# Performance work log

Measured on AMD Instinct MI355X. Metric: run time of the kernel, lower is better.

Reference implementation:

```python
"""Hybrid bidirectional encoder trunk (2 layers) applied to two request groups with shared weights.

Each layer: x += W_out( sigmoid(m_A) * HGRN2(xn) + sigmoid(m_B) * GLA(xn) ),  xn = RMSNorm(x)
            x += W_down( relu(W_up RMSNorm(x))^2 )
followed by one final RMSNorm. 16 learned meta tokens are prepended before layer 0 and dropped at the end.

Inputs:  x_prompt (BATCH, SEQ, D_MODEL), x_sample (DEC_BATCH, DEC_SEQ, D_MODEL), weights.
Outputs: (y_prompt (BATCH, SEQ, D_MODEL), y_sample (DEC_BATCH, DEC_SEQ, D_MODEL)).
"""
import jax, jax.numpy as jnp
from jax import lax
import numpy as np

D_MODEL = 1024
BATCH = 1
SEQ = 16384
DEPTH = 2
DEC_BATCH = 4
DEC_SEQ = 4096

N_META = 16
CHUNK = 64
A_HEADS = 8
A_DK = 128
A_DV = D_MODEL // A_HEADS
A_K = A_HEADS * A_DK
A_V = A_HEADS * A_DV
B_HEADS = 4
B_DK = D_MODEL // 2 // B_HEADS
B_DV = D_MODEL // B_HEADS
B_K = B_HEADS * B_DK
B_V = B_HEADS * B_DV
B_RANK = 16
GATE_TEMP = 16.0
D_FF = 4 * D_MODEL
EPS = 1e-6
LB_FLOOR = 1e-30
SPLITS = (A_K, A_K, A_K, A_V, A_V, B_K, B_K, B_V, 2 * B_RANK, B_V, D_MODEL, D_MODEL)
PROJ_DIM = 3 * A_K + 2 * A_V + 2 * B_K + 2 * B_V + 2 * B_RANK + 2 * D_MODEL


def rms_norm(x, gain):
    xf = x.astype(jnp.float32)
    y = xf * lax.rsqrt(jnp.mean(xf * xf, axis=-1, keepdims=True) + EPS)
    return (y * gain.astype(jnp.float32)).astype(x.dtype)


def split_heads(t, n_heads):
    b, l, _ = t.shape
    return t.reshape(b, l, n_heads, -1).transpose(0, 2, 1, 3)


def merge_heads(t):
    b, h, l, d = t.shape
    return t.transpose(0, 2, 1, 3).reshape(b, l, h * d)


def chunk_gla(q, k, v, logg):
    """Chunkwise gated linear recurrence S_t = diag(g_t) S_{t-1} + k_t v_t^T, o_t = S_t^T q_t.
    q, k, logg: [B,H,L,dk]; v: [B,H,L,dv]; logg <= 0. Sequence is zero-padded at the front to a
    multiple of CHUNK (padded keys/values are zero, padded decays are 1)."""
    out_dtype = v.dtype
    b, h, l, dk = q.shape
    dv = v.shape[-1]
    pad = (-l) % CHUNK
    padw = ((0, 0), (0, 0), (pad, 0), (0, 0))
    q, k, v, logg = [jnp.pad(t.astype(jnp.float32), padw) for t in (q, k, v, logg)]
    n = (l + pad) // CHUNK

    def to_chunks(t):
        return t.reshape(b, h, n, CHUNK, t.shape[-1]).transpose(2, 0, 1, 3, 4)

    qc, kc, vc = to_chunks(q), to_chunks(k), to_chunks(v)
    bc = jnp.cumsum(to_chunks(logg), axis=-2)
    causal = jnp.tril(jnp.ones((CHUNK, CHUNK), dtype=bool))[:, :, None]

    def step(state, inp):
        qi, ki, vi, bi = inp
        o = jnp.einsum('bhik,bhkv->bhiv', qi * jnp.exp(bi), state)
        diff = bi[:, :, :, None, :] - bi[:, :, None, :, :]
        dec = jnp.where(causal, jnp.exp(jnp.where(causal, diff, 0.0)), 0.0)
        scores = jnp.einsum('bhik,bhjk,bhijk->bhij', qi, ki, dec)
        o = o + jnp.einsum('bhij,bhjv->bhiv', scores, vi)
        b_last = bi[:, :, -1, :]
        state = jnp.exp(b_last)[..., None] * state + jnp.einsum(
            'bhjk,bhjv->bhkv', ki * jnp.exp(b_last[:, :, None, :] - bi), vi)
        return state, o

    s0 = jnp.zeros((b, h, dk, dv), jnp.float32)
    _, o = lax.scan(step, s0, (qc, kc, vc, bc))
    o = o.transpose(1, 2, 0, 3, 4).reshape(b, h, n * CHUNK, dv)[:, :, pad:]
    return o.astype(out_dtype)


def bidir_gla(q, k_fwd, k_bwd, v, lg_fwd, lg_bwd):
    """Forward scan + backward scan (separate decays / keys) summed."""
    rev = lambda t: jnp.flip(t, axis=2)
    fwd = chunk_gla(q, k_fwd, v, lg_fwd)
    bwd = rev(chunk_gla(rev(q), rev(k_bwd), rev(v), rev(lg_bwd)))
    return fwd + bwd


def gated_head_norm(o, gain, gate):
    """Per-head RMSNorm of the readout, learned gain, swish output gate. o: [B,H,L,dv]."""
    of = o.astype(jnp.float32)
    of = of * lax.rsqrt(jnp.mean(of * of, axis=-1, keepdims=True) + EPS)
    y = merge_heads(of) * gain.astype(jnp.float32) * jax.nn.silu(gate.astype(jnp.float32))
    return y.astype(gate.dtype)


def hgrn2_log_forget(z, lb):
    """log f = log(lb + (1 - lb) * sigmoid(z)), in float32 (lb floored inside the log)."""
    return jnp.logaddexp(jnp.log(jnp.maximum(lb, LB_FLOOR)),
                         jnp.log1p(-lb) + jax.nn.log_sigmoid(z.astype(jnp.float32)))


def layer_lower_bounds(lb_logits):
    """HGRN2 lower bounds: softmax over layers, cumulative sum, shifted so layer 0 has lb = 0."""
    p = jax.nn.softmax(lb_logits.astype(jnp.float32), axis=0)
    return jnp.cumsum(p, axis=0) - p[0:1]


def mixer(xn, w_in, lb, w_gate, b_gate, norm_a, norm_b, w_out):
    p = jnp.einsum('bld,dp->blp', xn, w_in)
    cuts = [int(c) for c in np.cumsum(SPLITS)[:-1]]
    (q_a, zf_fwd, zf_bwd, i_a, g_a,
     q_g, k_g, v_g, r_g, g_g, m_a, m_b) = jnp.split(p, cuts, axis=-1)

    lf_fwd = hgrn2_log_forget(zf_fwd, lb[0])
    lf_bwd = hgrn2_log_forget(zf_bwd, lb[1])
    k_fwd = -jnp.expm1(lf_fwd)
    k_bwd = -jnp.expm1(lf_bwd)
    o_a = bidir_gla(split_heads(q_a, A_HEADS), split_heads(k_fwd, A_HEADS), split_heads(k_bwd, A_HEADS),
                    split_heads(i_a, A_HEADS), split_heads(lf_fwd, A_HEADS), split_heads(lf_bwd, A_HEADS))
    y_a = gated_head_norm(o_a, norm_a, g_a)

    r_fwd, r_bwd = jnp.split(r_g, 2, axis=-1)
    lg_fwd = jax.nn.log_sigmoid((r_fwd @ w_gate[0] + b_gate[0]).astype(jnp.float32)) / GATE_TEMP
    lg_bwd = jax.nn.log_sigmoid((r_bwd @ w_gate[1] + b_gate[1]).astype(jnp.float32)) / GATE_TEMP
    qh = split_heads(q_g, B_HEADS) * (B_DK ** -0.5)
    kh = split_heads(k_g, B_HEADS)
    o_b = bidir_gla(qh, kh, kh, split_heads(v_g, B_HEADS),
                    split_heads(lg_fwd, B_HEADS), split_heads(lg_bwd, B_HEADS))
    y_b = gated_head_norm(o_b, norm_b, g_g)

    u = jax.nn.sigmoid(m_a) * y_a + jax.nn.sigmoid(m_b) * y_b
    return jnp.einsum('bld,de->ble', u, w_out)


def trunk(x, meta_tokens, attn_norm, w_in, lb_logits, w_gate, b_gate, norm_a, norm_b,
          w_out, mlp_norm, w_up, w_down, final_norm):
    b = x.shape[0]
    meta = jnp.broadcast_to(meta_tokens[None].astype(x.dtype), (b, N_META, x.shape[-1]))
    h = jnp.concatenate([meta, x], axis=1)
    lbs = layer_lower_bounds(lb_logits)
    for l in range(DEPTH):
        h = h + mixer(rms_norm(h, attn_norm[l]), w_in[l], lbs[l], w_gate[l], b_gate[l],
                      norm_a[l], norm_b[l], w_out[l])
        hn = rms_norm(h, mlp_norm[l])
        h = h + jnp.einsum('blf,fd->bld', jnp.square(jax.nn.relu(jnp.einsum('bld,df->blf', hn, w_up[l]))), w_down[l])
    h = rms_norm(h, final_norm)
    return h[:, N_META:]


def setup_inputs(seed: int = 0) -> dict:
    key = jax.random.key(seed)
    ks = jax.random.split(key, 16)
    f32 = jnp.float32
    nrm = lambda k, s: jax.random.normal(k, s, f32)
    return {
        "x_prompt": nrm(ks[0], (BATCH, SEQ, D_MODEL)),
        "x_sample": nrm(ks[1], (DEC_BATCH, DEC_SEQ, D_MODEL)),
        "meta_tokens": nrm(ks[2], (N_META, D_MODEL)),
        "attn_norm": 1.0 + 0.02 * nrm(ks[3], (DEPTH, D_MODEL)),
        "w_in": nrm(ks[4], (DEPTH, D_MODEL, PROJ_DIM)) * D_MODEL ** -0.5,
        "lb_logits": 0.5 * nrm(ks[5], (DEPTH, 2, A_K)),
        "w_gate": nrm(ks[6], (DEPTH, 2, B_RANK, B_K)) * B_RANK ** -0.5,
        "b_gate": 0.1 * nrm(ks[7], (DEPTH, 2, B_K)),
        "norm_a": 1.0 + 0.02 * nrm(ks[8], (DEPTH, A_V)),
        "norm_b": 1.0 + 0.02 * nrm(ks[9], (DEPTH, B_V)),
        "w_out": nrm(ks[10], (DEPTH, D_MODEL, D_MODEL)) * D_MODEL ** -0.5,
        "mlp_norm": 1.0 + 0.02 * nrm(ks[11], (DEPTH, D_MODEL)),
        "w_up": nrm(ks[12], (DEPTH, D_MODEL, D_FF)) * D_MODEL ** -0.5,
        "w_down": nrm(ks[13], (DEPTH, D_FF, D_MODEL)) * D_FF ** -0.5,
        "final_norm": 1.0 + 0.02 * nrm(ks[14], (D_MODEL,)),
    }


def reference(x_prompt, x_sample, meta_tokens, attn_norm, w_in, lb_logits, w_gate, b_gate,
              norm_a, norm_b, w_out, mlp_norm, w_up, w_down, final_norm):
    y_prompt = trunk(x_prompt, meta_tokens, attn_norm, w_in, lb_logits, w_gate, b_gate,
                     norm_a, norm_b, w_out, mlp_norm, w_up, w_down, final_norm)
    y_sample = trunk(x_sample, meta_tokens, attn_norm, w_in, lb_logits, w_gate, b_gate,
                     norm_a, norm_b, w_out, mlp_norm, w_up, w_down, final_norm)
    return (y_prompt, y_sample)
```

## Files before the change

### kernel.hip

```cpp
#include <hip/hip_runtime.h>
#include <hip/hip_cooperative_groups.h>
#include <stdint.h>
#include <stdio.h>
namespace cg = cooperative_groups;

typedef __attribute__((ext_vector_type(8))) short bf16x8;
typedef __attribute__((ext_vector_type(4))) float f32x4;
typedef unsigned short bf16_t;
typedef uint32_t u32x4 __attribute__((ext_vector_type(4)));
typedef uint32_t u32x2 __attribute__((ext_vector_type(2)));
typedef float fl4 __attribute__((ext_vector_type(4)));
#define MK4(a,b,c,d) ((u32x4){(uint32_t)(a),(uint32_t)(b),(uint32_t)(c),(uint32_t)(d)})
#define MK2(a,b) ((u32x2){(uint32_t)(a),(uint32_t)(b)})
#define MKF4(a,b,c,d) ((fl4){(a),(b),(c),(d)})

#define NTOKG 16384
#define MROWS 16512
#define MTILES 129
#define LSTRIDE 20185088
#define WOFF_A 0
#define WOFF_B (4096 * 1024)
#define WOFF_G (6400 * 1024)
#define WOFF_O (10496 * 1024)
#define WOFF_U (11520 * 1024)
#define WOFF_D (15616 * 1024)
#define LDS_BYTES 80896
#define NPHASES 48

struct Params {
  const float* x[2];
  const float* meta;
  const float* attn_norm;
  const float* w_in;
  const float* lb_logits;
  const float* w_gate;
  const float* b_gate;
  const float* norm_a;
  const float* norm_b;
  const float* w_out;
  const float* mlp_norm;
  const float* w_up;
  const float* w_down;
  const float* final_norm;
  float* out;
  bf16_t* W;
  bf16_t* X;
  bf16_t* R;
  bf16_t* O;
  bf16_t* HB;
  bf16_t* ST;
  float* GD;
  float* hmeta;
  unsigned* bar;
};

__device__ __forceinline__ uint32_t pack2(float a, float b) {
  uint32_t r;
  asm("v_cvt_pk_bf16_f32 %0, %1, %2" : "=v"(r) : "v"(a), "v"(b));
  return r;
}
__device__ __forceinline__ bf16_t f2bf(float f) { return (bf16_t)(pack2(f, f) & 0xffffu); }
__device__ __forceinline__ int opaque_tid(char* smem) {
  int lane;
  asm volatile("v_mbcnt_lo_u32_b32 %0, -1, 0\n\tv_mbcnt_hi_u32_b32 %0, -1, %0" : "=v"(lane));
  int* cnt = (int*)(smem + LDS_BYTES);
  int w = 0;
  if (lane == 0) w = atomicAdd(cnt, 1);
  w = __builtin_amdgcn_readfirstlane(w) & 3;
  __syncthreads();
  return w * 64 + lane;
}
__device__ __forceinline__ int opaque_bid() { int b = blockIdx.x; asm volatile("" : "+s"(b)); return b; }
template <int M>
__device__ __forceinline__ float shx(float v, int lane) {
  if (M < 32) return __builtin_bit_cast(float, __builtin_amdgcn_ds_swizzle(__builtin_bit_cast(int, v), 0x1f | (M << 10)));
  return __builtin_bit_cast(float, __builtin_amdgcn_ds_bpermute((lane ^ M) << 2, __builtin_bit_cast(int, v)));
}
__device__ __forceinline__ float bf2f(bf16_t b) { return __uint_as_float(((uint32_t)b) << 16); }
__device__ __forceinline__ size_t tiled_off(size_t row, int col, int K) {
  return (((row >> 7) * (size_t)(K >> 5) + (size_t)(col >> 5)) * 128 + (row & 127)) * 32 + (size_t)(col & 31);
}
__device__ __forceinline__ float sigmoidf_(float x) { return __builtin_amdgcn_rcpf(1.f + __builtin_amdgcn_exp2f(x * -1.4426950408889634f)); }

__device__ __forceinline__ int w_in_col(int R, float& scale) {
  scale = 1.f;
  if (R < 4096) return R;
  if (R < 6400) {
    int n = R - 4096;
    if (n >= 2080) return -1;
    if (n < 512) scale = 0.08838834764831845f;
    return 5120 + n;
  }
  int n = R - 6400;
  int tt = n >> 8, wv = n & 255;
  int wn = wv >> 7, nl = wv & 127;
  int qd = nl >> 5, ni = (nl >> 2) & 7, r = nl & 3;
  int grp = ni >> 2, seg = ni & 3;
  int ucol = tt * 64 + wn * 32 + qd * 8 + grp * 4 + r;
  int base = seg == 0 ? 4096 : seg == 1 ? 8224 : seg == 2 ? 7200 : 9248;
  return base + ucol;
}

__device__ __forceinline__ void phase_init(const Params& p, char* smem) {
  const int t = opaque_tid(smem);
  const int bid_ = opaque_bid();
  for (int idx = bid_ * 256 + t; idx < 2 * 128 * 256; idx += gridDim.x * 256) {
    int g = idx / (128 * 256), r = (idx / 256) % 128, c4 = idx % 256;
    int nvalid = g == 0 ? 16 : 64;
    fl4 v = MKF4(0.f, 0.f, 0.f, 0.f);
    if (r < nvalid) v = *(const fl4*)(p.meta + (size_t)(r & 15) * 1024 + c4 * 4);
    *(fl4*)(p.hmeta + ((size_t)g * 128 + r) * 1024 + c4 * 4) = v;
  }
  float* tile = (float*)smem;
  const int per_layer = 3904 + 1024;
  for (int id = bid_; id < 2 * per_layer; id += gridDim.x) {
    int l = id / per_layer, r = id % per_layer;
    const float* src; int ld; const float* gain = nullptr; int K, n0, k0;
    bf16_t* dst;
    int kind;
    int cbase = 0;
    if (r < 3904) {
      int rt = r >> 4, kt = r & 15;
      n0 = rt * 64; k0 = kt * 64; K = 1024;
      dst = p.W + (size_t)l * LSTRIDE;
      if (n0 < 10496) { kind = 0; src = p.w_in + (size_t)l * 1024 * 10272; ld = 10272; gain = p.attn_norm + l * 1024; }
      else if (n0 < 11520) { kind = 1; src = p.w_out + (size_t)l * 1024 * 1024; ld = 1024; cbase = n0 - 10496; }
      else { kind = 1; src = p.w_up + (size_t)l * 1024 * 4096; ld = 4096; cbase = n0 - 11520; gain = p.mlp_norm + l * 1024; }
    } else {
      int r2 = r - 3904;
      int rt = r2 >> 6, kt = r2 & 63;
      n0 = rt * 64; k0 = kt * 64; K = 4096;
      dst = p.W + (size_t)l * LSTRIDE + WOFF_D;
      kind = 1; src = p.w_down + (size_t)l * 4096 * 1024; ld = 1024; cbase = n0;
    }
    {
      int n = t & 63;
      float scale = 1.f; int col;
      if (kind == 0) col = w_in_col(n0 + n, scale); else col = cbase + n;
#pragma unroll 4
      for (int i = 0; i < 16; ++i) {
        int kk = (t >> 6) + 4 * i;
        float v = 0.f;
        if (col >= 0) {
          v = src[(size_t)(k0 + kk) * ld + col] * scale;
          if (gain) v *= gain[k0 + kk];
        }
        tile[kk * 65 + n] = v;
      }
    }
    __syncthreads();
    {
      int n = t >> 2, piece = t & 3;
      uint32_t pk[8];
#pragma unroll
      for (int e = 0; e < 8; ++e) {
        float a = tile[(piece * 16 + 2 * e) * 65 + n];
        float b = tile[(piece * 16 + 2 * e + 1) * 65 + n];
        pk[e] = pack2(a, b);
      }
      const int Rr = n0 + n, kk = k0 + piece * 16;
      u32x4* d = (u32x4*)(dst + ((size_t)((Rr >> 8) * (K >> 5) + (kk >> 5)) * 256 + (Rr & 255)) * 32 + (kk & 31));
      d[0] = MK4(pk[0], pk[1], pk[2], pk[3]);
      d[1] = MK4(pk[4], pk[5], pk[6], pk[7]);
    }
    __syncthreads();
  }
}

enum { EPI_G1A = 0, EPI_G1B, EPI_GATES, EPI_WOUT, EPI_UP, EPI_DOWN };

template <int EPI>
__device__ __forceinline__ void gemm_phase(const Params& p, int l, int g, char* smem) {
  constexpr bool NORM = (EPI == EPI_G1A || EPI == EPI_G1B || EPI == EPI_GATES || EPI == EPI_UP);
  constexpr int K = (EPI == EPI_DOWN) ? 4096 : 1024;
  constexpr int NT = EPI == EPI_G1A ? 16 : EPI == EPI_G1B ? 9 : EPI == EPI_GATES ? 16 : EPI == EPI_WOUT ? 4 : EPI == EPI_UP ? 16 : 4;
  constexpr int WOFF = EPI == EPI_G1A ? WOFF_A : EPI == EPI_G1B ? WOFF_B : EPI == EPI_GATES ? WOFF_G : EPI == EPI_WOUT ? WOFF_O : EPI == EPI_UP ? WOFF_U : WOFF_D;
  constexpr int NK = K / 32;
  const bf16_t* Wl = p.W + (size_t)l * LSTRIDE + WOFF;
  bf16_t* As = (bf16_t*)smem;
  bf16_t* Bs = As + 2 * 128 * 32;
  float* rss = (float*)(Bs + 2 * 256 * 32);
  const int bid_ = opaque_bid();
  const int t = opaque_tid(smem), lane = t & 63, w = t >> 6, wm = w >> 1, wn = w & 1;
  const int quad = lane >> 4, l15 = lane & 15;
  const int nvalid_meta = g == 0 ? 16 : 64;

  for (int tile = bid_; tile < MTILES * NT; tile += gridDim.x) {
    const int mt = tile / NT, nt = tile % NT;
    const bf16_t* Ab = NORM ? p.HB + (size_t)mt * 128 * 1024 : p.X + (size_t)mt * 128 * K;
    const bf16_t* Bg = Wl + (size_t)nt * 256 * K;
    const bool do_mma = !(mt == 128 && wm == 1) && !(EPI == EPI_G1B && nt == 8 && wn == 1);

    f32x4 acc[4][8];
#pragma unroll
    for (int a = 0; a < 4; ++a)
#pragma unroll
      for (int b = 0; b < 8; ++b) acc[a][b] = (f32x4){0.f, 0.f, 0.f, 0.f};
    float ss[2] = {0.f, 0.f};
    int t_l = t;
    asm volatile("" : "+v"(t_l));
    const uint32_t voffA = (uint32_t)((t_l >> 2) * 64 + (((t_l & 3) ^ (((t_l >> 5) & 1) << 1)) * 16));
    const uint32_t voffB0 = (uint32_t)((t_l >> 2) * 64 + ((t_l & 3) * 16));
    const uint32_t voffB1 = (uint32_t)((t_l >> 2) * 64 + (((t_l & 3) ^ 2) * 16));
    const char* Abase = (const char*)Ab;
    const char* Bbase = (const char*)Bg;
    const int rpiece = quad ^ (((l15 >> 3) & 1) << 1);
#define GLDS(gp, lp) __builtin_amdgcn_global_load_lds((const __attribute__((address_space(1))) void*)(gp), (__attribute__((address_space(3))) void*)(lp), 16, 0, 0)
#define G_DMA(KT, BUF) do { \
      _Pragma("unroll") for (int i = 0; i < 2; ++i) \
        GLDS(Abase + (size_t)(KT) * 8192 + (size_t)i * 4096 + voffA, (char*)(As + (BUF) * 4096) + (i * 256 + t) * 16); \
      _Pragma("unroll") for (int i = 0; i < 4; ++i) \
        GLDS(Bbase + (size_t)(KT) * 16384 + (size_t)i * 4096 + ((i & 1) ? voffB1 : voffB0), (char*)(Bs + (BUF) * 8192) + (i * 256 + t) * 16); } while (0)
#define G_COMPUTE(BUF) do { \
      if (NORM) { \
        _Pragma("unroll") for (int i = 0; i < 2; ++i) { \
          const u32x4 av = *(const u32x4*)((const char*)(As + (BUF) * 4096) + (i * 256 + t) * 16); \
          const uint32_t uu[4] = {av.x, av.y, av.z, av.w}; \
          _Pragma("unroll") for (int e = 0; e < 4; ++e) { \
            const float lo = __uint_as_float(uu[e] << 16), hi = __uint_as_float(uu[e] & 0xffff0000u); \
            ss[i] += lo * lo + hi * hi; } } } \
      if (do_mma) { \
      const bf16_t* Aw = As + (BUF) * 4096; const bf16_t* Bw = Bs + (BUF) * 8192; \
      bf16x8 af[4], bfr[8]; \
      _Pragma("unroll") for (int mi = 0; mi < 4; ++mi) af[mi] = *(const bf16x8*)(Aw + (wm * 64 + mi * 16 + l15) * 32 + rpiece * 8); \
      _Pragma("unroll") for (int ni = 0; ni < 8; ++ni) bfr[ni] = *(const bf16x8*)(Bw + (wn * 128 + (l15 >> 2) * 32 + ni * 4 + (l15 & 3)) * 32 + rpiece * 8); \
      __builtin_amdgcn_s_setprio(1); \
      _Pragma("unroll") for (int ni = 0; ni < 8; ++ni) \
        _Pragma("unroll") for (int mi = 0; mi < 4; ++mi) \
          acc[mi][ni] = __builtin_amdgcn_mfma_f32_16x16x32_bf16(bfr[ni], af[mi], acc[mi][ni], 0, 0, 0); \
      __builtin_amdgcn_s_setprio(0); } } while (0)

    G_DMA(0, 0);
#pragma unroll 1
    for (int kt = 0; kt < NK; kt += 2) {
      asm volatile("s_waitcnt vmcnt(0)" ::: "memory");
      __syncthreads();
      G_DMA(kt + 1, 1);
      G_COMPUTE(0);
      asm volatile("s_waitcnt vmcnt(0)" ::: "memory");
      __syncthreads();
      { const int kn = (kt + 2 < NK) ? kt + 2 : NK - 1; G_DMA(kn, 0); }
      G_COMPUTE(1);
    }
    asm volatile("s_waitcnt vmcnt(0)" ::: "memory");
    __syncthreads();
#undef GLDS
#undef G_DMA
#undef G_COMPUTE

    int quad_e = quad, l15_e = l15, t_e = t;
    asm volatile("" : "+v"(quad_e), "+v"(l15_e), "+v"(t_e));
    if (NORM) {
#pragma unroll
      for (int i = 0; i < 2; ++i) {
        float s = ss[i];
        s += shx<1>(s, lane); s += shx<2>(s, lane);
        if ((t_e & 3) == 0) rss[(t_e >> 2) + 64 * i] = rsqrtf(s * (1.f / 1024.f) + 1e-6f);
      }
      __syncthreads();
    }
    if (do_mma) {
#pragma unroll
    for (int mi = 0; mi < 4; ++mi) {
      __builtin_amdgcn_sched_barrier(0);
      const int rl = wm * 64 + mi * 16 + l15_e;
      const size_t grow = (size_t)mt * 128 + rl;
      const float rs = NORM ? rss[rl] : 1.f;
      const int cw = wn * 128 + quad_e * 32;
      if (EPI == EPI_G1A) {
        const int region = nt >> 2;
        bf16_t* xp = p.X + grow * 4096 + nt * 256 + cw;
#pragma unroll
        for (int c = 0; c < 4; ++c) {
          float v[8];
#pragma unroll
          for (int e = 0; e < 8; ++e) v[e] = acc[mi][2 * c + (e >> 2)][e & 3] * rs;
          if (region == 1 || region == 2) {
            float lb[8] = {0.f, 0.f, 0.f, 0.f, 0.f, 0.f, 0.f, 0.f};
            if (l == 1) {
              const float* l0p = p.lb_logits + (region - 1) * 1024 + ((nt * 256 + cw + c * 8) & 1023);
              const fl4 a0 = *(const fl4*)l0p, a1 = *(const fl4*)(l0p + 4);
              const fl4 b0 = *(const fl4*)(l0p + 2048), b1 = *(const fl4*)(l0p + 2052);
              lb[0] = sigmoidf_(b0.x - a0.x); lb[1] = sigmoidf_(b0.y - a0.y);
              lb[2] = sigmoidf_(b0.z - a0.z); lb[3] = sigmoidf_(b0.w - a0.w);
              lb[4] = sigmoidf_(b1.x - a1.x); lb[5] = sigmoidf_(b1.y - a1.y);
              lb[6] = sigmoidf_(b1.z - a1.z); lb[7] = sigmoidf_(b1.w - a1.w);
            }
#pragma unroll
            for (int e = 0; e < 8; ++e) {
              const float f = fmaxf(lb[e], 1e-30f) + (1.f - lb[e]) * sigmoidf_(v[e]);
              v[e] = __builtin_amdgcn_logf(f);
            }
          }
          *(u32x4*)(xp + c * 8) = MK4(pack2(v[0], v[1]), pack2(v[2], v[3]), pack2(v[4], v[5]), pack2(v[6], v[7]));
        }
      } else if (EPI == EPI_G1B) {
        if (nt < 8) {
          bf16_t* xp = p.X + grow * 2048 + nt * 256 + cw;
#pragma unroll
          for (int c = 0; c < 4; ++c)
            *(u32x4*)(xp + c * 8) = MK4(pack2(acc[mi][2 * c][0] * rs, acc[mi][2 * c][1] * rs), pack2(acc[mi][2 * c][2] * rs, acc[mi][2 * c][3] * rs),
                                        pack2(acc[mi][2 * c + 1][0] * rs, acc[mi][2 * c + 1][1] * rs), pack2(acc[mi][2 * c + 1][2] * rs, acc[mi][2 * c + 1][3] * rs));
        } else if (cw == 0) {
          bf16_t* rp = p.R + grow * 32;
#pragma unroll
          for (int c = 0; c < 4; ++c)
            *(u32x4*)(rp + c * 8) = MK4(pack2(acc[mi][2 * c][0] * rs, acc[mi][2 * c][1] * rs), pack2(acc[mi][2 * c][2] * rs, acc[mi][2 * c][3] * rs),
                                        pack2(acc[mi][2 * c + 1][0] * rs, acc[mi][2 * c + 1][1] * rs), pack2(acc[mi][2 * c + 1][2] * rs, acc[mi][2 * c + 1][3] * rs));
        }
      } else if (EPI == EPI_GATES) {
        const int uc = nt * 64 + wn * 32 + quad_e * 8;
        const u32x4 oa = *(const u32x4*)(p.O + grow * 2048 + uc);
        const u32x4 ob = *(const u32x4*)(p.O + grow * 2048 + 1024 + uc);
        const uint32_t oau[4] = {oa.x, oa.y, oa.z, oa.w}, obu[4] = {ob.x, ob.y, ob.z, ob.w};
        float u[8];
#pragma unroll
        for (int grp = 0; grp < 2; ++grp)
#pragma unroll
          for (int r = 0; r < 4; ++r) {
            const int idx = grp * 4 + r;
            const float ga = acc[mi][grp * 4 + 0][r] * rs, ma = acc[mi][grp * 4 + 1][r] * rs;
            const float gb = acc[mi][grp * 4 + 2][r] * rs, mb = acc[mi][grp * 4 + 3][r] * rs;
            const float ona = (idx & 1) ? __uint_as_float(oau[idx >> 1] & 0xffff0000u) : __uint_as_float(oau[idx >> 1] << 16);
            const float onb = (idx & 1) ? __uint_as_float(obu[idx >> 1] & 0xffff0000u) : __uint_as_float(obu[idx >> 1] << 16);
            u[idx] = sigmoidf_(ma) * (ga * sigmoidf_(ga)) * ona + sigmoidf_(mb) * (gb * sigmoidf_(gb)) * onb;
          }
        *(u32x4*)(p.X + tiled_off(grow, uc, 1024)) = MK4(pack2(u[0], u[1]), pack2(u[2], u[3]), pack2(u[4], u[5]), pack2(u[6], u[7]));
      } else if (EPI == EPI_WOUT || EPI == EPI_DOWN) {
        const bool meta = (mt == 128);
        if (!meta || rl < nvalid_meta) {
          const float* hin; float* hout;
          if (meta) { hout = p.hmeta + ((size_t)g * 128 + rl) * 1024; hin = hout; }
          else {
            const size_t trow = (size_t)mt * 128 + rl;
            hout = p.out + ((size_t)g * NTOKG + trow) * 1024;
            hin = (EPI == EPI_WOUT && l == 0) ? p.x[g] + trow * 1024 : hout;
          }
          const int col0 = nt * 256 + cw;
          bf16_t* hb = p.HB + tiled_off(grow, col0, 1024);
#pragma unroll
          for (int c = 0; c < 4; ++c) {
            const fl4 h0 = *(const fl4*)(hin + col0 + c * 8), h1 = *(const fl4*)(hin + col0 + c * 8 + 4);
            const fl4 o0 = MKF4(h0.x + acc[mi][2 * c][0], h0.y + acc[mi][2 * c][1], h0.z + acc[mi][2 * c][2], h0.w + acc[mi][2 * c][3]);
            const fl4 o1 = MKF4(h1.x + acc[mi][2 * c + 1][0], h1.y + acc[mi][2 * c + 1][1], h1.z + acc[mi][2 * c + 1][2], h1.w + acc[mi][2 * c + 1][3]);
            *(fl4*)(hout + col0 + c * 8) = o0;
            *(fl4*)(hout + col0 + c * 8 + 4) = o1;
            *(u32x4*)(hb + c * 8) = MK4(pack2(o0.x, o0.y), pack2(o0.z, o0.w), pack2(o1.x, o1.y), pack2(o1.z, o1.w));
          }
        }
      } else if (EPI == EPI_UP) {
        bf16_t* xp = p.X + tiled_off(grow, nt * 256 + cw, 4096);
#pragma unroll
        for (int c = 0; c < 4; ++c) {
          float v[8];
#pragma unroll
          for (int e = 0; e < 8; ++e) { const float a = fmaxf(acc[mi][2 * c + (e >> 2)][e & 3] * rs, 0.f); v[e] = a * a; }
          *(u32x4*)(xp + c * 8) = MK4(pack2(v[0], v[1]), pack2(v[2], v[3]), pack2(v[4], v[5]), pack2(v[6], v[7]));
        }
      }
    }
    }
  }
}

template <int MIX, int PASS>
__device__ __forceinline__ void scan_phase(const Params& p, int l, int g, char* smem) {
  constexpr int NH = MIX ? 4 : 8;
  constexpr int NDV = MIX ? 4 : 2;
  constexpr int XLD = MIX ? 2048 : 4096;
  bf16_t* QS = (bf16_t*)smem;
  bf16_t* KS = QS + 64 * 136;
  bf16_t* KT = KS + 64 * 136;
  bf16_t* LG = KT;
  bf16_t* Pm = QS;
  bf16_t* SmT = KS;
  bf16_t* VT = KT + 128 * 72;
  bf16_t* RS = VT + 64 * 72;
  float* em = (float*)(RS + 64 * 24);
  float* el = em + 128;
  float* tot = el + 128;
  const int bid_ = opaque_bid();
  const int t_outer = opaque_tid(smem);
  const int sps = g == 0 ? 16 : 4;
  constexpr bool do_out = (PASS == 3);
  const bf16_t* Xg = p.X;

  for (int item = bid_; item < 512; item += gridDim.x) {
    int t = t_outer;
    asm volatile("" : "+v"(t));
    const int lane = t & 63, w = t >> 6, quad = lane >> 4, l15 = lane & 15;
    const int dir = item & 1;
    const int dvb = (item >> 1) % NDV;
    const int head = ((item >> 1) / NDV) % NH;
    const int seg = item >> 5;
    const int seq = seg / sps;
    const bool first = (seg % sps) == 0;
    const int nsteps = 16 + (first ? 1 : 0);
    int qcol, kcol, vcol;
    bf16_t* Og; int OLD;
    if (MIX == 0) {
      qcol = head * 128; kcol = 1024 + dir * 1024 + head * 128; vcol = 3072 + head * 128 + dvb * 64;
      Og = p.O + dir * 1024 + head * 128 + dvb * 64; OLD = 2048;
    } else {
      qcol = head * 128; kcol = 512 + head * 128; vcol = 1024 + head * 256 + dvb * 64;
      Og = p.X + (size_t)MROWS * 2048 + (size_t)dir * MROWS * 1024 + head * 256 + dvb * 64; OLD = 1024;
    }
    bf16x8 wgf[2]; float bgv[2][4];
    if (MIX == 1) {
#pragma unroll
      for (int ct = 0; ct < 2; ++ct) {
        const int cc = 16 * (2 * w + ct) + l15;
        bf16x8 v = (bf16x8){0, 0, 0, 0, 0, 0, 0, 0};
        if (quad < 2) {
#pragma unroll
          for (int e = 0; e < 8; ++e)
            v[e] = (short)f2bf(p.w_gate[((size_t)(l * 2 + dir) * 16 + quad * 8 + e) * 512 + head * 128 + cc]);
        }
        wgf[ct] = v;
#pragma unroll
        for (int r = 0; r < 4; ++r) bgv[ct][r] = p.b_gate[(l * 2 + dir) * 512 + head * 128 + 16 * (2 * w + ct) + quad * 4 + r];
      }
    }
    f32x4 S[8];
#pragma unroll
    for (int a = 0; a < 8; ++a) S[a] = (f32x4){0.f, 0.f, 0.f, 0.f};
    if (do_out) {
      int s2 = dir == 0 ? seq * sps : seq * sps + sps - 1;
      const int stp = dir == 0 ? 1 : -1;
      for (; s2 != seg; s2 += stp) {
        const int item2 = ((s2 * NH + head) * NDV + dvb) * 2 + dir;
        const bf16_t* L = p.ST + (size_t)item2 * 8192;
        const float* G = p.GD + ((s2 * 8 + head) * 2 + dir) * 128;
#pragma unroll
        for (int a = 0; a < 8; ++a)
#pragma unroll
          for (int r = 0; r < 4; ++r) {
            const int k = 16 * (2 * w + (a >> 2)) + quad * 4 + r;
            S[a][r] = __builtin_amdgcn_exp2f(G[k]) * S[a][r] + bf2f(L[(a * 4 + r) * 256 + t]);
          }
      }
    }
    float gacc0 = 0.f, gacc1 = 0.f;

    u32x4 qr[4], kr[4], vr[2], rr;
    auto step_rows = [&](int s, int& rowbase, int& nv) {
      bool meta;
      if (dir == 0) { meta = first && s == 0; rowbase = (seg * 16 + s - (first ? 1 : 0)) * 64; }
      else { meta = (s == 16); rowbase = (seg * 16 + 15 - s) * 64; }
      if (meta) { rowbase = NTOKG + seq * 16; nv = 16; } else nv = 64;
    };
    const char* Xq = (const char*)(Xg + qcol);
    const char* Xk = (const char*)(Xg + kcol);
    const char* Xv = (const char*)(Xg + vcol);
    const char* Rb = (const char*)(p.R + dir * 16);
    auto gload = [&](int s) {
      int rowbase, nv; step_rows(s, rowbase, nv);
#pragma unroll
      for (int j = 0; j < 4; ++j) {
        const int i = (t >> 4) + 16 * j;
        const int mr = dir ? rowbase + nv - 1 - i : rowbase + i;
        u32x4 z = MK4(0, 0, 0, 0);
        if (i < nv) {
          const uint32_t vo = (uint32_t)(mr * XLD + (t & 15) * 8) * 2u;
          qr[j] = do_out ? *(const u32x4*)(Xq + vo) : z;
          kr[j] = *(const u32x4*)(Xk + vo);
        } else { qr[j] = z; kr[j] = z; }
      }
      {
        const int i = t >> 2;
        const int mr = dir ? rowbase + nv - 1 - i : rowbase + i;
        vr[0] = MK4(0, 0, 0, 0); vr[1] = vr[0];
        if (i < nv) {
          const uint32_t vo = (uint32_t)(mr * XLD + (t & 3) * 16) * 2u;
          vr[0] = *(const u32x4*)(Xv + vo); vr[1] = *(const u32x4*)(Xv + vo + 16);
        }
      }
      if (MIX == 1) {
        rr = MK4(0, 0, 0, 0);
        if (t < 128) {
          const int i = t >> 1;
          const int mr = dir ? rowbase + nv - 1 - i : rowbase + i;
          if (i < nv) rr = *(const u32x4*)(Rb + (uint32_t)(mr * 32 + (t & 1) * 8) * 2u);
        }
      }
    };
    gload(0);

    for (int s = 0; s < nsteps; ++s) {
      int rowbase, nv; step_rows(s, rowbase, nv);
#pragma unroll
      for (int j = 0; j < 4; ++j) {
        const int i = (t >> 4) + 16 * j;
        if (do_out) *(u32x4*)(QS + i * 136 + (t & 15) * 8) = qr[j];
        *(u32x4*)(KS + i * 136 + (t & 15) * 8) = kr[j];
      }
      {
        const int i = t >> 2, piece = t & 3;
        uint32_t vv[8] = {vr[0].x, vr[0].y, vr[0].z, vr[0].w, vr[1].x, vr[1].y, vr[1].z, vr[1].w};
        bf16_t* vtw = VT + piece * 16 * 72 + i;
#pragma unroll
        for (int e = 0; e < 16; ++e) vtw[e * 72] = (bf16_t)((vv[e >> 1] >> ((e & 1) * 16)) & 0xffffu);
      }
// ... 118 lines not shown
          const int k0 = 16 * (2 * w + (a >> 2)) + quad * 4;
          const int v = 16 * (a & 3) + l15;
          const fl4 e = *(const fl4*)(em + k0);
          S[a][0] *= e.x; S[a][1] *= e.y; S[a][2] *= e.z; S[a][3] *= e.w;
          *(u32x2*)(SmT + v * 136 + k0) = MK2(pack2(S[a][0], S[a][1]), pack2(S[a][2], S[a][3]));
        }
        __syncthreads();
        f32x4 oa[4];
#pragma unroll
        for (int vt = 0; vt < 4; ++vt) {
          oa[vt] = (f32x4){0.f, 0.f, 0.f, 0.f};
#pragma unroll
          for (int ks = 0; ks < 4; ++ks) {
            bf16x8 sf = *(const bf16x8*)(SmT + (16 * vt + l15) * 136 + ks * 32 + quad * 8);
            oa[vt] = __builtin_amdgcn_mfma_f32_16x16x32_bf16(sf, qf[ks], oa[vt], 0, 0, 0);
          }
        }
#pragma unroll
        for (int js = 0; js < 2; ++js) {
          bf16x8 pfr = *(const bf16x8*)(Pm + (16 * w + l15) * 72 + js * 32 + quad * 8);
#pragma unroll
          for (int vt = 0; vt < 4; ++vt) {
            bf16x8 vf = *(const bf16x8*)(VT + (16 * vt + l15) * 72 + js * 32 + quad * 8);
            oa[vt] = __builtin_amdgcn_mfma_f32_16x16x32_bf16(vf, pfr, oa[vt], 0, 0, 0);
          }
        }
        {
          const int i = 16 * w + l15;
          if (i < nv) {
            const int mr = dir ? rowbase + nv - 1 - i : rowbase + i;
            bf16_t* op = (bf16_t*)((char*)Og + (uint32_t)(mr * OLD + quad * 4) * 2u);
#pragma unroll
            for (int vt = 0; vt < 4; ++vt) *(u32x2*)(op + 16 * vt) = MK2(pack2(oa[vt][0], oa[vt][1]), pack2(oa[vt][2], oa[vt][3]));
          }
        }
      } else {
#pragma unroll
        for (int a = 0; a < 8; ++a) {
          const int k0 = 16 * (2 * w + (a >> 2)) + quad * 4;
          const fl4 e = *(const fl4*)(em + k0);
          S[a][0] *= e.x; S[a][1] *= e.y; S[a][2] *= e.z; S[a][3] *= e.w;
        }
      }
#pragma unroll
      for (int js = 0; js < 2; ++js) {
        bf16x8 kf[2];
#pragma unroll
        for (int ktl = 0; ktl < 2; ++ktl) kf[ktl] = *(const bf16x8*)(KT + (16 * (2 * w + ktl) + l15) * 72 + js * 32 + quad * 8);
#pragma unroll
        for (int vt = 0; vt < 4; ++vt) {
          bf16x8 vf = *(const bf16x8*)(VT + (16 * vt + l15) * 72 + js * 32 + quad * 8);
#pragma unroll
          for (int ktl = 0; ktl < 2; ++ktl)
            S[ktl * 4 + vt] = __builtin_amdgcn_mfma_f32_16x16x32_bf16(kf[ktl], vf, S[ktl * 4 + vt], 0, 0, 0);
        }
      }
#pragma unroll
      for (int a = 0; a < 8; ++a) {
        const int k0 = 16 * (2 * w + (a >> 2)) + quad * 4;
        const fl4 e = *(const fl4*)(el + k0);
        S[a][0] *= e.x; S[a][1] *= e.y; S[a][2] *= e.z; S[a][3] *= e.w;
      }
      __syncthreads();
    }
    if (!do_out) {
      bf16_t* L = p.ST + (size_t)item * 8192;
#pragma unroll
      for (int a = 0; a < 8; ++a)
#pragma unroll
        for (int r = 0; r < 4; ++r) L[(a * 4 + r) * 256 + t] = f2bf(S[a][r]);
      if (dvb == 0 && t < 64) *(float2*)(p.GD + ((seg * 8 + head) * 2 + dir) * 128 + 2 * t) = make_float2(gacc0, gacc1);
    }
  }
}

__device__ __forceinline__ void phase_hn(const Params& p, int l, char* smem) {
  const int bid_ = opaque_bid();
  const int t = opaque_tid(smem), lane = t & 63, w = t >> 6;
  const bf16_t* Y1 = p.X + (size_t)MROWS * 2048;
  const bf16_t* Y2 = Y1 + (size_t)MROWS * 1024;
  for (int row = bid_ * 4 + w; row < MROWS; row += gridDim.x * 4) {
    bf16_t* oa = p.O + (size_t)row * 2048 + lane * 16;
    float xa[16], xb[16];
    {
      u32x4 a0 = *(const u32x4*)(oa), a1 = *(const u32x4*)(oa + 8);
      u32x4 b0 = *(const u32x4*)(oa + 1024), b1 = *(const u32x4*)(oa + 1032);
      uint32_t ua[8] = {a0.x, a0.y, a0.z, a0.w, a1.x, a1.y, a1.z, a1.w};
      uint32_t ub[8] = {b0.x, b0.y, b0.z, b0.w, b1.x, b1.y, b1.z, b1.w};
#pragma unroll
      for (int e = 0; e < 8; ++e) {
        xa[2 * e] = __uint_as_float(ua[e] << 16) + __uint_as_float(ub[e] << 16);
        xa[2 * e + 1] = __uint_as_float(ua[e] & 0xffff0000u) + __uint_as_float(ub[e] & 0xffff0000u);
      }
      const bf16_t* y1 = Y1 + (size_t)row * 1024 + lane * 16;
      const bf16_t* y2 = Y2 + (size_t)row * 1024 + lane * 16;
      u32x4 c0 = *(const u32x4*)(y1), c1 = *(const u32x4*)(y1 + 8);
      u32x4 d0 = *(const u32x4*)(y2), d1 = *(const u32x4*)(y2 + 8);
      uint32_t uc[8] = {c0.x, c0.y, c0.z, c0.w, c1.x, c1.y, c1.z, c1.w};
      uint32_t ud[8] = {d0.x, d0.y, d0.z, d0.w, d1.x, d1.y, d1.z, d1.w};
#pragma unroll
      for (int e = 0; e < 8; ++e) {
        xb[2 * e] = __uint_as_float(uc[e] << 16) + __uint_as_float(ud[e] << 16);
        xb[2 * e + 1] = __uint_as_float(uc[e] & 0xffff0000u) + __uint_as_float(ud[e] & 0xffff0000u);
      }
    }
    float sa = 0.f, sb = 0.f;
#pragma unroll
    for (int e = 0; e < 16; ++e) { sa += xa[e] * xa[e]; sb += xb[e] * xb[e]; }
    sa += shx<1>(sa, lane); sa += shx<2>(sa, lane); sa += shx<4>(sa, lane);
    sb += shx<1>(sb, lane); sb += shx<2>(sb, lane); sb += shx<4>(sb, lane); sb += shx<8>(sb, lane);
    const float ra = rsqrtf(sa * (1.f / 128.f) + 1e-6f);
    const float rb = rsqrtf(sb * (1.f / 256.f) + 1e-6f);
    const float* na = p.norm_a + l * 1024 + lane * 16;
    const float* nb = p.norm_b + l * 1024 + lane * 16;
    uint32_t pa[8], pb[8];
#pragma unroll
    for (int e = 0; e < 8; ++e) {
      pa[e] = pack2(xa[2 * e] * ra * na[2 * e], xa[2 * e + 1] * ra * na[2 * e + 1]);
      pb[e] = pack2(xb[2 * e] * rb * nb[2 * e], xb[2 * e + 1] * rb * nb[2 * e + 1]);
    }
    *(u32x4*)(oa) = MK4(pa[0], pa[1], pa[2], pa[3]);
    *(u32x4*)(oa + 8) = MK4(pa[4], pa[5], pa[6], pa[7]);
    *(u32x4*)(oa + 1024) = MK4(pb[0], pb[1], pb[2], pb[3]);
    *(u32x4*)(oa + 1032) = MK4(pb[4], pb[5], pb[6], pb[7]);
  }
}

__device__ __forceinline__ void phase_final(const Params& p, char* smem) {
  const int bid_ = opaque_bid();
  const int t = opaque_tid(smem), lane = t & 63, w = t >> 6;
  for (int row = bid_ * 4 + w; row < 2 * NTOKG; row += gridDim.x * 4) {
    float* hp = p.out + (size_t)row * 1024;
    fl4 v[4];
    float s = 0.f;
#pragma unroll
    for (int j = 0; j < 4; ++j) {
      v[j] = *(const fl4*)(hp + j * 256 + lane * 4);
      s += v[j].x * v[j].x + v[j].y * v[j].y + v[j].z * v[j].z + v[j].w * v[j].w;
    }
    s += shx<1>(s, lane); s += shx<2>(s, lane); s += shx<4>(s, lane);
    s += shx<8>(s, lane); s += shx<16>(s, lane); s += shx<32>(s, lane);
    const float rs = rsqrtf(s * (1.f / 1024.f) + 1e-6f);
#pragma unroll
    for (int j = 0; j < 4; ++j) {
      const fl4 gn = *(const fl4*)(p.final_norm + j * 256 + lane * 4);
      fl4 o = MKF4(v[j].x * rs * gn.x, v[j].y * rs * gn.y, v[j].z * rs * gn.z, v[j].w * rs * gn.w);
      *(fl4*)(hp + j * 256 + lane * 4) = o;
    }
  }
}

__device__ __forceinline__ void phase_xcvt(const Params& p, int g, char* smem) {
  const int bid_ = opaque_bid();
  const int t = opaque_tid(smem);
  for (int idx = bid_ * 256 + t; idx < MROWS * 128; idx += gridDim.x * 256) {
    const int row = idx >> 7, c8 = idx & 127;
    const float* src = row < NTOKG ? p.x[g] + (size_t)row * 1024 + c8 * 8 : p.hmeta + ((size_t)g * 128 + (row - NTOKG)) * 1024 + c8 * 8;
    const fl4 a = *(const fl4*)src, b = *(const fl4*)(src + 4);
    *(u32x4*)(p.HB + tiled_off((size_t)row, c8 * 8, 1024)) = MK4(pack2(a.x, a.y), pack2(a.z, a.w), pack2(b.x, b.y), pack2(b.z, b.w));
  }
}

__device__ __forceinline__ void run_phase(const Params& p, int ph, char* smem) {
  if (ph == 0) { phase_init(p, smem); return; }
  if (ph == NPHASES - 1) { phase_final(p, smem); return; }
  const int q = ph - 1;
  const int g = q / 23, r = q % 23;
  if (r == 0) { phase_xcvt(p, g, smem); return; }
  const int l = (r - 1) / 11, st = (r - 1) % 11;
  switch (st) {
    case 0: gemm_phase<EPI_G1A>(p, l, g, smem); break;
    case 1: scan_phase<0, 1>(p, l, g, smem); break;
    case 2: scan_phase<0, 3>(p, l, g, smem); break;
    case 3: gemm_phase<EPI_G1B>(p, l, g, smem); break;
    case 4: scan_phase<1, 1>(p, l, g, smem); break;
    case 5: scan_phase<1, 3>(p, l, g, smem); break;
    case 6: phase_hn(p, l, smem); break;
    case 7: gemm_phase<EPI_GATES>(p, l, g, smem); break;
    case 8: gemm_phase<EPI_WOUT>(p, l, g, smem); break;
    case 9: gemm_phase<EPI_UP>(p, l, g, smem); break;
    default: gemm_phase<EPI_DOWN>(p, l, g, smem); break;
  }
}

template <int ST>
__global__ void __launch_bounds__(256, 2) pk(Params p, int l, int g) {
  extern __shared__ __attribute__((aligned(16))) char smem[];
  if (ST == 100) phase_init(p, smem);
  else if (ST == 101) phase_final(p, smem);
  else if (ST == 102) phase_xcvt(p, g, smem);
  else if (ST == 0) gemm_phase<EPI_G1A>(p, l, g, smem);
  else if (ST == 1) scan_phase<0, 1>(p, l, g, smem);
  else if (ST == 2) scan_phase<0, 3>(p, l, g, smem);
  else if (ST == 3) gemm_phase<EPI_G1B>(p, l, g, smem);
  else if (ST == 4) scan_phase<1, 1>(p, l, g, smem);
  else if (ST == 5) scan_phase<1, 3>(p, l, g, smem);
  else if (ST == 6) phase_hn(p, l, smem);
  else if (ST == 7) gemm_phase<EPI_GATES>(p, l, g, smem);
  else if (ST == 8) gemm_phase<EPI_WOUT>(p, l, g, smem);
  else if (ST == 9) gemm_phase<EPI_UP>(p, l, g, smem);
  else gemm_phase<EPI_DOWN>(p, l, g, smem);
}


#define XB_TMO      128
#define XB_XCNT(j)  (256  + 64 * (j))
#define XB_XSUB(j)  (1280 + 64 * (j))
#define XB_XGEN(j)  (2304 + 64 * (j))
#define XB_TOP      3328
#define XB_TOPGEN   3392
#define XCD_BAR_WORDS 3456
#define XB_SPIN_CAP (1u << 22)
#define LAS __attribute__((address_space(3)))
__device__ __forceinline__ unsigned xb_ld(unsigned* p)              { return __hip_atomic_load(p, __ATOMIC_RELAXED, __HIP_MEMORY_SCOPE_AGENT); }
__device__ __forceinline__ unsigned xb_add(unsigned* p, unsigned v) { return __hip_atomic_fetch_add(p, v, __ATOMIC_RELAXED, __HIP_MEMORY_SCOPE_AGENT); }
__device__ __forceinline__ unsigned xb_xcc_id() { return (unsigned)__builtin_amdgcn_s_getreg((3 << 11) | 20) & 0xFu; }
#define XB_SPIN(cond, bar) do { unsigned _sp = 0; while (cond) { __builtin_amdgcn_s_sleep(1); \
    if ((++_sp & 255u) == 0u) { if (xb_ld(&(bar)[XB_TMO])) break; if (_sp > XB_SPIN_CAP) { atomicAdd(&(bar)[XB_TMO], 1u); break; } } } } while (0)

__device__ __forceinline__ void xcd_barrier_complete(unsigned* bar, unsigned x, unsigned& nloc, unsigned& nx) {
  const unsigned G = gridDim.x * gridDim.y * gridDim.z;
  unsigned sum, cnt, mine, sp = 0u;
  for (;;) {
    sum = 0u; cnt = 0u; mine = 0u;
#pragma unroll
    for (unsigned j = 0; j < 16; ++j) { const unsigned c = xb_ld(&bar[XB_XCNT(j)]); sum += c; cnt += (c > 0u) ? 1u : 0u; mine = (j == x) ? c : mine; }
    if (sum == G) break;
    __builtin_amdgcn_s_sleep(1);
    if ((++sp & 255u) == 0u) { if (xb_ld(&bar[XB_TMO])) break; if (sp > XB_SPIN_CAP) { atomicAdd(&bar[XB_TMO], 1u); break; } }
  }
  nloc = mine > 0u ? mine : 1u; nx = cnt > 0u ? cnt : 1u;
}

__device__ __forceinline__ void xcd_barrier(unsigned* bar, volatile LAS unsigned* st, bool leader_thread) {
  asm volatile("s_waitcnt vmcnt(0)" ::: "memory");
  __syncthreads();
  if (leader_thread) {
    const unsigned x = xb_xcc_id();
    __builtin_amdgcn_s_waitcnt(0);
    unsigned nloc = st[0], nx = st[1];
    if (nloc == 0u) { xcd_barrier_complete(bar, x, nloc, nx); st[0] = nloc; st[1] = nx; }
    const unsigned old = xb_add(&bar[XB_XSUB(x)], 1u);
    const unsigned gen = old / nloc;
    if (old + 1u == (gen + 1u) * nloc) {
      __builtin_amdgcn_fence(__ATOMIC_RELEASE, "agent");
      asm volatile("s_waitcnt vmcnt(0)" ::: "memory");
      const unsigned og = xb_add(&bar[XB_TOP], 1u);
      const unsigned tg = og / nx;
      if (og + 1u == (tg + 1u) * nx) xb_add(&bar[XB_TOPGEN], 1u);
      else XB_SPIN(xb_ld(&bar[XB_TOPGEN]) == tg, bar);
      __builtin_amdgcn_fence(__ATOMIC_ACQUIRE, "agent");
      xb_add(&bar[XB_XGEN(x)], 1u);
      asm volatile("s_waitcnt vmcnt(0)" ::: "memory");
    } else {
      XB_SPIN(xb_ld(&bar[XB_XGEN(x)]) == gen, bar);
      __builtin_amdgcn_fence(__ATOMIC_ACQUIRE, "agent");
      asm volatile("s_waitcnt vmcnt(0)" ::: "memory");
    }
  }
  __syncthreads();
}

#ifndef MULTI_LAUNCH
__global__ void __launch_bounds__(256, 2) mega(Params p, int plo, int phi, int coop) {
  extern __shared__ __attribute__((aligned(16))) char smem[];
  volatile LAS unsigned* st = (volatile LAS unsigned*)(smem + LDS_BYTES + 16);
  {
    const int t0 = opaque_tid(smem);
    if (t0 == 0) { st[0] = 0u; st[1] = 0u; (void)xb_add(&p.bar[XB_XCNT(xb_xcc_id())], 1u); }
    __syncthreads();
  }
  for (int ph = plo; ph < phi; ++ph) {
    run_phase(p, ph, smem);
    if (coop && ph + 1 < phi) {
      if (ph == 0) cg::this_grid().sync();
      else { const int tb = opaque_tid(smem); xcd_barrier(p.bar, st, tb == 0); }
    }
  }
}

#endif

static inline size_t align_up(size_t x) { return (x + 255) & ~(size_t)255; }

extern "C" void kernel_launch(void* const* d_in, const int* in_sizes, int n_in,
                              void* d_out, int out_size, void* d_ws, size_t ws_size,
                              hipStream_t stream) {
  Params p{};
  p.x[0] = (const float*)d_in[0];
  p.x[1] = (const float*)d_in[1];
  p.meta = (const float*)d_in[2];
  p.attn_norm = (const float*)d_in[3];
  p.w_in = (const float*)d_in[4];
  p.lb_logits = (const float*)d_in[5];
  p.w_gate = (const float*)d_in[6];
  p.b_gate = (const float*)d_in[7];
  p.norm_a = (const float*)d_in[8];
  p.norm_b = (const float*)d_in[9];
  p.w_out = (const float*)d_in[10];
  p.mlp_norm = (const float*)d_in[11];
  p.w_up = (const float*)d_in[12];
  p.w_down = (const float*)d_in[13];
  p.final_norm = (const float*)d_in[14];
  p.out = (float*)d_out;
  char* ws = (char*)d_ws;
  size_t off = 0;
  p.W = (bf16_t*)(ws + off); off = align_up(off + (size_t)2 * LSTRIDE * 2);
  p.X = (bf16_t*)(ws + off); off = align_up(off + (size_t)MROWS * 4096 * 2);
  p.R = (bf16_t*)(ws + off); off = align_up(off + (size_t)MROWS * 32 * 2);
  p.O = (bf16_t*)(ws + off); off = align_up(off + (size_t)MROWS * 2048 * 2);
  p.HB = (bf16_t*)(ws + off); off = align_up(off + (size_t)MROWS * 1024 * 2);
  p.ST = (bf16_t*)(ws + off); off = align_up(off + (size_t)512 * 8192 * 2);
  p.GD = (float*)(ws + off); off = align_up(off + (size_t)16 * 8 * 2 * 128 * 4);
  p.hmeta = (float*)(ws + off); off = align_up(off + (size_t)2 * 128 * 1024 * 4);
  p.bar = (unsigned*)(ws + off); off = align_up(off + (size_t)XCD_BAR_WORDS * 4);
  if (off > ws_size) { fprintf(stderr, "workspace too small: need %zu have %zu\n", off, ws_size); return; }

#ifdef MULTI_LAUNCH
#define LAUNCH_PK(ST, l, g) do { \
    static bool attr_set_##ST = false; \
    if (!attr_set_##ST) { (void)hipFuncSetAttribute((const void*)pk<ST>, hipFuncAttributeMaxDynamicSharedMemorySize, LDS_BYTES + 32); attr_set_##ST = true; } \
    hipLaunchKernelGGL(pk<ST>, dim3(512), dim3(256), LDS_BYTES + 32, stream, p, l, g); } while (0)
  LAUNCH_PK(100, 0, 0);
  for (int g = 0; g < 2; ++g)
    for (int l = 0; l < 2; ++l) {
      if (l == 0) LAUNCH_PK(102, l, g);
      LAUNCH_PK(0, l, g); LAUNCH_PK(1, l, g); LAUNCH_PK(2, l, g); LAUNCH_PK(3, l, g); LAUNCH_PK(4, l, g); LAUNCH_PK(5, l, g);
      LAUNCH_PK(6, l, g); LAUNCH_PK(7, l, g); LAUNCH_PK(8, l, g); LAUNCH_PK(9, l, g); LAUNCH_PK(10, l, g);
    }
  LAUNCH_PK(101, 0, 0);
#else
  static int grid_blocks = 0;
  if (!grid_blocks) {
    (void)hipFuncSetAttribute((const void*)mega, hipFuncAttributeMaxDynamicSharedMemorySize, LDS_BYTES + 32);
    int dev = 0, cus = 0, per_cu = 0;
    (void)hipGetDevice(&dev);
    (void)hipDeviceGetAttribute(&cus, hipDeviceAttributeMultiprocessorCount, dev);
    (void)hipOccupancyMaxActiveBlocksPerMultiprocessor(&per_cu, (const void*)mega, 256, LDS_BYTES + 32);
    if (per_cu < 1) per_cu = 1;
    if (per_cu > 2) per_cu = 2;
    grid_blocks = cus * per_cu;
  }
  (void)hipMemsetAsync(p.bar, 0, (size_t)XCD_BAR_WORDS * 4, stream);
  int plo = 0, phi = NPHASES, coop = 1;
  void* args[] = {&p, &plo, &phi, &coop};
  hipError_t e = hipLaunchCooperativeKernel((const void*)mega, dim3(grid_blocks), dim3(256), args, LDS_BYTES + 32, stream);
  if (e != hipSuccess) fprintf(stderr, "cooperative launch failed: %s (grid %d)\n", hipGetErrorString(e), grid_blocks);
#endif
}
```

Before: 6.892 ms.

## Precompute RMSNorm row sums in producer epilogues instead of per-tile recompute

Drops the per-tile sum-of-squares that every N-tile of the normalized GEMMs recomputed from the LDS A tile. Row sums of squares are now accumulated once, via atomics in the W_out/W_down epilogues and in the input conversion phase, and stored in two per-row float buffers that the normalized GEMMs read in their epilogue. The DMA address setup is also changed to use scalar base pointers with wave-uniform LDS offsets. The cost is atomic traffic, buffer zeroing, and a dependence on correct ping-pong ordering between the RSA and RSB buffers across phases. The norm is also computed from fp32 values rather than bf16, which slightly changes numerics.

```diff
diff --git a/kernel.hip b/kernel.hip
--- a/kernel.hip
+++ b/kernel.hip
@@ -48,6 +48,8 @@
   bf16_t* R;
   bf16_t* O;
   bf16_t* HB;
+  float* RSA;
+  float* RSB;
   bf16_t* ST;
   float* GD;
   float* hmeta;
@@ -185,6 +187,8 @@
   const int quad = lane >> 4, l15 = lane & 15;
   const int nvalid_meta = g == 0 ? 16 : 64;
 
+  if (EPI == EPI_G1A) for (int i = bid_ * 256 + t; i < MROWS; i += gridDim.x * 256) p.RSB[i] = 0.f;
+  if (EPI == EPI_UP) for (int i = bid_ * 256 + t; i < MROWS; i += gridDim.x * 256) p.RSA[i] = 0.f;
   for (int tile = bid_; tile < MTILES * NT; tile += gridDim.x) {
     const int mt = tile / NT, nt = tile % NT;
     const bf16_t* Ab = NORM ? p.HB + (size_t)mt * 128 * 1024 : p.X + (size_t)mt * 128 * K;
@@ -196,7 +200,6 @@
     for (int a = 0; a < 4; ++a)
 #pragma unroll
       for (int b = 0; b < 8; ++b) acc[a][b] = (f32x4){0.f, 0.f, 0.f, 0.f};
-    float ss[2] = {0.f, 0.f};
     int t_l = t;
     asm volatile("" : "+v"(t_l));
     const uint32_t voffA = (uint32_t)((t_l >> 2) * 64 + (((t_l & 3) ^ (((t_l >> 5) & 1) << 1)) * 16));
@@ -205,20 +208,15 @@
     const char* Abase = (const char*)Ab;
     const char* Bbase = (const char*)Bg;
     const int rpiece = quad ^ (((l15 >> 3) & 1) << 1);
+    const int w_s = __builtin_amdgcn_readfirstlane(t_l >> 6);
 #define GLDS(gp, lp) __builtin_amdgcn_global_load_lds((const __attribute__((address_space(1))) void*)(gp), (__attribute__((address_space(3))) void*)(lp), 16, 0, 0)
 #define G_DMA(KT, BUF) do { \
-      _Pragma("unroll") for (int i = 0; i < 2; ++i) \
-        GLDS(Abase + (size_t)(KT) * 8192 + (size_t)i * 4096 + voffA, (char*)(As + (BUF) * 4096) + (i * 256 + t) * 16); \
-      _Pragma("unroll") for (int i = 0; i < 4; ++i) \
-        GLDS(Bbase + (size_t)(KT) * 16384 + (size_t)i * 4096 + ((i & 1) ? voffB1 : voffB0), (char*)(Bs + (BUF) * 8192) + (i * 256 + t) * 16); } while (0)
+      const char* ua = Abase + (size_t)(KT) * 8192; const char* ub = Bbase + (size_t)(KT) * 16384; \
+      asm volatile("" : "+s"(ua), "+s"(ub));     \
+      char* la = (char*)(As + (BUF) * 4096) + w_s * 1024; char* lb = (char*)(Bs + (BUF) * 8192) + w_s * 1024;     \
+      _Pragma("unroll") for (int i = 0; i < 2; ++i) GLDS(ua + i * 4096 + voffA, la + i * 4096); \
+      _Pragma("unroll") for (int i = 0; i < 4; ++i) GLDS(ub + i * 4096 + ((i & 1) ? voffB1 : voffB0), lb + i * 4096); } while (0)
 #define G_COMPUTE(BUF) do { \
-      if (NORM) { \
-        _Pragma("unroll") for (int i = 0; i < 2; ++i) { \
-          const u32x4 av = *(const u32x4*)((const char*)(As + (BUF) * 4096) + (i * 256 + t) * 16); \
-          const uint32_t uu[4] = {av.x, av.y, av.z, av.w}; \
-          _Pragma("unroll") for (int e = 0; e < 4; ++e) { \
-            const float lo = __uint_as_float(uu[e] << 16), hi = __uint_as_float(uu[e] & 0xffff0000u); \
-            ss[i] += lo * lo + hi * hi; } } } \
       if (do_mma) { \
       const bf16_t* Aw = As + (BUF) * 4096; const bf16_t* Bw = Bs + (BUF) * 8192; \
       bf16x8 af[4], bfr[8]; \
@@ -250,22 +248,13 @@
 
     int quad_e = quad, l15_e = l15, t_e = t;
     asm volatile("" : "+v"(quad_e), "+v"(l15_e), "+v"(t_e));
-    if (NORM) {
-#pragma unroll
-      for (int i = 0; i < 2; ++i) {
-        float s = ss[i];
-        s += shx<1>(s, lane); s += shx<2>(s, lane);
-        if ((t_e & 3) == 0) rss[(t_e >> 2) + 64 * i] = rsqrtf(s * (1.f / 1024.f) + 1e-6f);
-      }
-      __syncthreads();
-    }
     if (do_mma) {
 #pragma unroll
     for (int mi = 0; mi < 4; ++mi) {
       __builtin_amdgcn_sched_barrier(0);
       const int rl = wm * 64 + mi * 16 + l15_e;
       const size_t grow = (size_t)mt * 128 + rl;
-      const float rs = NORM ? rss[rl] : 1.f;
+      const float rs = NORM ? rsqrtf((EPI == EPI_UP ? p.RSB : p.RSA)[grow] * (1.f / 1024.f) + 1e-6f) : 1.f;
       const int cw = wn * 128 + quad_e * 32;
       if (EPI == EPI_G1A) {
         const int region = nt >> 2;
@@ -328,6 +317,7 @@
         *(u32x4*)(p.X + tiled_off(grow, uc, 1024)) = MK4(pack2(u[0], u[1]), pack2(u[2], u[3]), pack2(u[4], u[5]), pack2(u[6], u[7]));
       } else if (EPI == EPI_WOUT || EPI == EPI_DOWN) {
         const bool meta = (mt == 128);
+        float hsq = 0.f;
         if (!meta || rl < nvalid_meta) {
           const float* hin; float* hout;
           if (meta) { hout = p.hmeta + ((size_t)g * 128 + rl) * 1024; hin = hout; }
@@ -346,8 +336,11 @@
             *(fl4*)(hout + col0 + c * 8) = o0;
             *(fl4*)(hout + col0 + c * 8 + 4) = o1;
             *(u32x4*)(hb + c * 8) = MK4(pack2(o0.x, o0.y), pack2(o0.z, o0.w), pack2(o1.x, o1.y), pack2(o1.z, o1.w));
-          }
-        }
+            hsq += o0.x * o0.x + o0.y * o0.y + o0.z * o0.z + o0.w * o0.w + o1.x * o1.x + o1.y * o1.y + o1.z * o1.z + o1.w * o1.w;
+          }
+        }
+        hsq += shx<16>(hsq, lane); hsq += shx<32>(hsq, lane);
+        if (quad_e == 0 && (!meta || rl < nvalid_meta)) atomicAdd((EPI == EPI_WOUT ? p.RSB : p.RSA) + grow, hsq);
       } else if (EPI == EPI_UP) {
         bf16_t* xp = p.X + tiled_off(grow, nt * 256 + cw, 4096);
 #pragma unroll
@@ -772,12 +765,20 @@
 
 __device__ __forceinline__ void phase_xcvt(const Params& p, int g, char* smem) {
   const int bid_ = opaque_bid();
-  const int t = opaque_tid(smem);
-  for (int idx = bid_ * 256 + t; idx < MROWS * 128; idx += gridDim.x * 256) {
-    const int row = idx >> 7, c8 = idx & 127;
-    const float* src = row < NTOKG ? p.x[g] + (size_t)row * 1024 + c8 * 8 : p.hmeta + ((size_t)g * 128 + (row - NTOKG)) * 1024 + c8 * 8;
-    const fl4 a = *(const fl4*)src, b = *(const fl4*)(src + 4);
-    *(u32x4*)(p.HB + tiled_off((size_t)row, c8 * 8, 1024)) = MK4(pack2(a.x, a.y), pack2(a.z, a.w), pack2(b.x, b.y), pack2(b.z, b.w));
+  const int t = opaque_tid(smem), lane = t & 63, w = t >> 6;
+  for (int row = bid_ * 4 + w; row < MROWS; row += gridDim.x * 4) {
+    const float* src = row < NTOKG ? p.x[g] + (size_t)row * 1024 : p.hmeta + ((size_t)g * 128 + (row - NTOKG)) * 1024;
+    float ssq = 0.f;
+#pragma unroll
+    for (int j = 0; j < 2; ++j) {
+      const int c8 = j * 64 + lane;
+      const fl4 a = *(const fl4*)(src + c8 * 8), b = *(const fl4*)(src + c8 * 8 + 4);
+      ssq += a.x * a.x + a.y * a.y + a.z * a.z + a.w * a.w + b.x * b.x + b.y * b.y + b.z * b.z + b.w * b.w;
+      *(u32x4*)(p.HB + tiled_off((size_t)row, c8 * 8, 1024)) = MK4(pack2(a.x, a.y), pack2(a.z, a.w), pack2(b.x, b.y), pack2(b.z, b.w));
+    }
+    ssq += shx<1>(ssq, lane); ssq += shx<2>(ssq, lane); ssq += shx<4>(ssq, lane);
+    ssq += shx<8>(ssq, lane); ssq += shx<16>(ssq, lane); ssq += shx<32>(ssq, lane);
+    if (lane == 0) p.RSA[row] = ssq;
   }
 }
 
@@ -930,6 +931,8 @@
   p.R = (bf16_t*)(ws + off); off = align_up(off + (size_t)MROWS * 32 * 2);
   p.O = (bf16_t*)(ws + off); off = align_up(off + (size_t)MROWS * 2048 * 2);
   p.HB = (bf16_t*)(ws + off); off = align_up(off + (size_t)MROWS * 1024 * 2);
+  p.RSA = (float*)(ws + off); off = align_up(off + (size_t)MROWS * 4);
+  p.RSB = (float*)(ws + off); off = align_up(off + (size_t)MROWS * 4);
   p.ST = (bf16_t*)(ws + off); off = align_up(off + (size_t)512 * 8192 * 2);
   p.GD = (float*)(ws + off); off = align_up(off + (size_t)16 * 8 * 2 * 128 * 4);
   p.hmeta = (float*)(ws + off); off = align_up(off + (size_t)2 * 128 * 1024 * 4);
```

Result: no change. 6.763 ms (-1.9%).
